# Optimization experiments

Hardware: AMD Instinct MI355X
Metric: run time of the kernel (lower is better)

## Reference

```python
import math
import jax, jax.numpy as jnp
from jax import lax
import numpy as np

D_MODEL = 1024
BATCH = 4
SEQ = 4096
DEPTH = 2

PLE_DIM = 256
HEAD_DIM = 64
ROPE_THETA = 10000.0
Q_BLOCK = 128
NEG = -1e30
BIG = 1e30
EPS = 1e-6
H_A = 8
W_A = H_A * HEAD_DIM
FORGET_BIAS_MEAN = 4.0
H_B = 8
G_B = 2
W_B = H_B * HEAD_DIM
KV_B = G_B * HEAD_DIM
L_CMP = 32
CMP_STRIDE = 16
CMP_HIDDEN = 256
L_SEL = 64
TOP_N = 16
SEL_Q_BLOCK = 64
WINDOW = 512
H_C = 4
DH_C = HEAD_DIM
W_C = H_C * 2 * DH_C
N_BRANCH = 3
SPLIT_SIZES = (W_A, W_A, W_A, H_A, W_A,
               W_B, KV_B, KV_B, KV_B, KV_B, KV_B, KV_B, 3 * H_B, W_B,
               2 * H_C * DH_C, 2 * H_C * DH_C, W_C, W_C,
               N_BRANCH * D_MODEL)
N_IN = sum(SPLIT_SIZES)


def rmsnorm(x, g):
    xf = x.astype(jnp.float32)
    y = xf * lax.rsqrt(jnp.mean(xf * xf, axis=-1, keepdims=True) + EPS)
    return (y * g.astype(jnp.float32)).astype(x.dtype)


def rope(t, positions):
    half = t.shape[-1] // 2
    inv_freq = ROPE_THETA ** (-jnp.arange(half, dtype=jnp.float32) / half)
    ang = positions.astype(jnp.float32)[:, :, None, None] * inv_freq
    cos, sin = jnp.cos(ang), jnp.sin(ang)
    tf = t.astype(jnp.float32)
    t1, t2 = tf[..., :half], tf[..., half:]
    return jnp.concatenate([t1 * cos - t2 * sin, t2 * cos + t1 * sin], axis=-1).astype(t.dtype)


def split_cols(proj):
    points = np.cumsum(np.array(SPLIT_SIZES))[:-1].tolist()
    return jnp.split(proj, points, axis=-1)


def forgetting_attention(q, k, v, logf):
    B, S, H, Dh = q.shape
    nb = S // Q_BLOCK
    scale = Dh ** -0.5
    c = jnp.cumsum(logf, axis=1)
    c_keys = c.transpose(0, 2, 1)
    q_blocks = q.reshape(B, nb, Q_BLOCK, H, Dh).transpose(1, 0, 2, 3, 4)
    c_blocks = c.reshape(B, nb, Q_BLOCK, H).transpose(1, 0, 3, 2)
    kpos = jnp.arange(S)

    def block(args):
        n, qi, ci = args
        s = jnp.einsum('bqhd,bkhd->bhqk', qi, k, preferred_element_type=jnp.float32) * scale
        s = s + ci[..., None] - c_keys[:, :, None, :]
        qpos = n * Q_BLOCK + jnp.arange(Q_BLOCK)
        mask = kpos[None, :] <= qpos[:, None]
        prob = jax.nn.softmax(jnp.where(mask, s, NEG), axis=-1)
        return jnp.einsum('bhqk,bkhd->bqhd', prob.astype(v.dtype), v)

    out = lax.map(block, (jnp.arange(nb), q_blocks, c_blocks))
    return out.transpose(1, 0, 2, 3, 4).reshape(B, S, H, Dh)


def compress_blocks(t, pe, w1, b1, w2):
    B, S, G, Dh = t.shape
    n_c = (S - L_CMP) // CMP_STRIDE + 1
    idx = jnp.arange(n_c)[:, None] * CMP_STRIDE + jnp.arange(L_CMP)[None, :]
    blocks = t[:, idx] + pe[None, None, :, None, :]
    flat = blocks.transpose(0, 1, 3, 2, 4).reshape(B, n_c, G, L_CMP * Dh)
    hid = jax.nn.silu(flat @ w1 + b1)
    return hid @ w2


def nsa_attention(q, q_rot, k_cmp, v_cmp, k_sel, v_sel, k_win, v_win, gates):
    B, S, H, Dh = q.shape
    G = k_sel.shape[2]
    hpg = H // G
    scale = Dh ** -0.5
    n_c = k_cmp.shape[1]
    n_sel = S // L_SEL
    top_n = min(TOP_N, n_sel)
    t = jnp.arange(S)

    qg = q.reshape(B, S, G, hpg, Dh)
    s_c = jnp.einsum('bsghd,bcgd->bghsc', qg, k_cmp, preferred_element_type=jnp.float32) * scale
    c_end = jnp.arange(n_c) * CMP_STRIDE + L_CMP - 1
    mask_c = c_end[None, :] <= t[:, None]
    p_c = jax.nn.softmax(jnp.where(mask_c, s_c, NEG), axis=-1) * mask_c
    o_cmp = jnp.einsum('bghsc,bcgd->bsghd', p_c.astype(v_cmp.dtype), v_cmp).reshape(B, S, H, Dh)

    c_start = jnp.arange(n_c) * CMP_STRIDE
    j_start = jnp.arange(n_sel) * L_SEL
    cover = ((c_start[:, None] < j_start[None, :] + L_SEL)
             & (c_start[:, None] + L_CMP > j_start[None, :])).astype(jnp.float32)
    imp = jnp.einsum('bghsc,cj->bgsj', p_c, cover)
    jj = jnp.arange(n_sel)[None, :]
    tb = (t // L_SEL)[:, None]
    valid = jj <= tb
    forced = (jj == 0) | (jj == tb) | (jj == tb - 1)
    score = jnp.where(forced, BIG, jnp.where(valid, imp, -BIG))
    _, sel_idx = lax.top_k(score, top_n)

    ks_blk = k_sel.reshape(B, n_sel, L_SEL, G, Dh).transpose(0, 3, 1, 2, 4)
    vs_blk = v_sel.reshape(B, n_sel, L_SEL, G, Dh).transpose(0, 3, 1, 2, 4)
    nqb = S // SEL_Q_BLOCK
    q_sb = q_rot.reshape(B, nqb, SEL_Q_BLOCK, G, hpg, Dh).transpose(1, 0, 3, 2, 4, 5)
    idx_sb = sel_idx.reshape(B, G, nqb, SEL_Q_BLOCK, top_n).transpose(2, 0, 1, 3, 4)
    bi = jnp.arange(B)[:, None, None, None]
    gi = jnp.arange(G)[None, :, None, None]

    def sel_block(args):
        n, qi, ii = args
        kg = ks_blk[bi, gi, ii]
        vg = vs_blk[bi, gi, ii]
        s = jnp.einsum('bgqhd,bgqnld->bghqnl', qi, kg, preferred_element_type=jnp.float32) * scale
        kpos = ii[..., None] * L_SEL + jnp.arange(L_SEL)
        qpos = n * SEL_Q_BLOCK + jnp.arange(SEL_Q_BLOCK)
        mask = kpos <= qpos[None, None, :, None, None]
        s = jnp.where(mask[:, :, None], s, NEG).reshape(B, G, hpg, SEL_Q_BLOCK, top_n * L_SEL)
        prob = jax.nn.softmax(s, axis=-1).reshape(B, G, hpg, SEL_Q_BLOCK, top_n, L_SEL)
        return jnp.einsum('bghqnl,bgqnld->bqghd', prob.astype(vg.dtype), vg)

    o_sel = lax.map(sel_block, (jnp.arange(nqb), q_sb, idx_sb))
    o_sel = o_sel.transpose(1, 0, 2, 3, 4, 5).reshape(B, S, H, Dh)

    kw_pad = jnp.pad(k_win, ((0, 0), (WINDOW, 0), (0, 0), (0, 0)))
    vw_pad = jnp.pad(v_win, ((0, 0), (WINDOW, 0), (0, 0), (0, 0)))
    nwb = S // Q_BLOCK
    q_wb = q_rot.reshape(B, nwb, Q_BLOCK, G, hpg, Dh).transpose(1, 0, 2, 3, 4, 5)
    ii_ = jnp.arange(Q_BLOCK)[:, None]
    jw = jnp.arange(Q_BLOCK + WINDOW)[None, :]
    band = (jw > ii_) & (jw <= ii_ + WINDOW)

    def win_block(args):
        n, qi = args
        kk = lax.dynamic_slice_in_dim(kw_pad, n * Q_BLOCK, Q_BLOCK + WINDOW, axis=1)
        vv = lax.dynamic_slice_in_dim(vw_pad, n * Q_BLOCK, Q_BLOCK + WINDOW, axis=1)
        s = jnp.einsum('bqghd,bkgd->bghqk', qi, kk, preferred_element_type=jnp.float32) * scale
        mask = band & (n * Q_BLOCK + jw - WINDOW >= 0)
        prob = jax.nn.softmax(jnp.where(mask, s, NEG), axis=-1)
        return jnp.einsum('bghqk,bkgd->bqghd', prob.astype(vv.dtype), vv)

    o_win = lax.map(win_block, (jnp.arange(nwb), q_wb))
    o_win = o_win.transpose(1, 0, 2, 3, 4, 5).reshape(B, S, H, Dh)

    return gates[..., 0:1] * o_cmp + gates[..., 1:2] * o_sel + gates[..., 2:3] * o_win


def differential_attention(q, k, v, lam, lam_init, subln_g):
    B, S, H, _, Dh = q.shape
    nb = S // Q_BLOCK
    scale = Dh ** -0.5
    q_blocks = q.reshape(B, nb, Q_BLOCK, H, 2, Dh).transpose(1, 0, 2, 3, 4, 5)
    kpos = jnp.arange(S)

    def block(args):
        n, qi = args
        s = jnp.einsum('bqhmd,bkhmd->bhmqk', qi, k, preferred_element_type=jnp.float32) * scale
        qpos = n * Q_BLOCK + jnp.arange(Q_BLOCK)
        mask = kpos[None, :] <= qpos[:, None]
        prob = jax.nn.softmax(jnp.where(mask, s, NEG), axis=-1)
        w = prob[:, :, 0] - lam * prob[:, :, 1]
        return jnp.einsum('bhqk,bkhe->bqhe', w.astype(v.dtype), v)

    out = lax.map(block, (jnp.arange(nb), q_blocks))
    out = out.transpose(1, 0, 2, 3, 4).reshape(B, S, H, 2 * Dh)
    return rmsnorm(out, subln_g) * (1.0 - lam_init)


def setup_inputs(seed: int = 0) -> dict:
    key = jax.random.key(seed)
    ks = jax.random.split(key, 24)
    f32 = jnp.float32

    def nrm(k, shape, scale):
        return jax.random.normal(k, shape, f32) * scale

    x = nrm(ks[0], (BATCH, SEQ, D_MODEL), 1.0)
    p = nrm(ks[1], (DEPTH, BATCH, SEQ, PLE_DIM), 1.0)
    offset = jax.random.randint(ks[2], (BATCH, 1), 0, 1024, dtype=jnp.int32)
    positions = offset + jnp.arange(SEQ, dtype=jnp.int32)[None, :]
    return {
        'x': x,
        'p': p,
        'positions': positions,
        'norm_g': 1.0 + nrm(ks[3], (DEPTH, D_MODEL), 0.02),
        'w_in': nrm(ks[4], (DEPTH, D_MODEL, N_IN), D_MODEL ** -0.5),
        'b_forget': FORGET_BIAS_MEAN + nrm(ks[5], (DEPTH, H_A), 0.5),
        'cmp_pe_k': nrm(ks[6], (DEPTH, L_CMP, HEAD_DIM), 0.1),
        'cmp_w1_k': nrm(ks[7], (DEPTH, L_CMP * HEAD_DIM, CMP_HIDDEN), (L_CMP * HEAD_DIM) ** -0.5),
        'cmp_b1_k': nrm(ks[8], (DEPTH, CMP_HIDDEN), 0.01),
        'cmp_w2_k': nrm(ks[9], (DEPTH, CMP_HIDDEN, HEAD_DIM), CMP_HIDDEN ** -0.5),
        'cmp_pe_v': nrm(ks[10], (DEPTH, L_CMP, HEAD_DIM), 0.1),
        'cmp_w1_v': nrm(ks[11], (DEPTH, L_CMP * HEAD_DIM, CMP_HIDDEN), (L_CMP * HEAD_DIM) ** -0.5),
        'cmp_b1_v': nrm(ks[12], (DEPTH, CMP_HIDDEN), 0.01),
        'cmp_w2_v': nrm(ks[13], (DEPTH, CMP_HIDDEN, HEAD_DIM), CMP_HIDDEN ** -0.5),
        'diff_lam': nrm(ks[14], (DEPTH, 4, DH_C), 0.1),
        'diff_subln_g': 1.0 + nrm(ks[15], (DEPTH, 2 * DH_C), 0.02),
        'w_br_a': nrm(ks[16], (DEPTH, W_A, D_MODEL), W_A ** -0.5),
        'w_br_b': nrm(ks[17], (DEPTH, W_B, D_MODEL), W_B ** -0.5),
        'w_br_c': nrm(ks[18], (DEPTH, W_C, D_MODEL), W_C ** -0.5),
        'w_out': nrm(ks[19], (DEPTH, D_MODEL, D_MODEL), D_MODEL ** -0.5),
        'w_ple': nrm(ks[20], (DEPTH, PLE_DIM, D_MODEL), PLE_DIM ** -0.5),
        'w_ple_gate': nrm(ks[21], (DEPTH, D_MODEL, D_MODEL), D_MODEL ** -0.5),
        'final_g': 1.0 + nrm(ks[22], (D_MODEL,), 0.02),
    }


def reference(x, p, positions, norm_g, w_in, b_forget, cmp_pe_k, cmp_w1_k, cmp_b1_k, cmp_w2_k,
              cmp_pe_v, cmp_w1_v, cmp_b1_v, cmp_w2_v, diff_lam, diff_subln_g,
              w_br_a, w_br_b, w_br_c, w_out, w_ple, w_ple_gate, final_g):
    B, S, D = x.shape
    for i in range(DEPTH):
        h = rmsnorm(x, norm_g[i])
        proj = jnp.einsum('bsd,dn->bsn', h, w_in[i])
        (qa, ka, va, fa, za,
         qb, kcb, vcb, ksb, vsb, kwb, vwb, gb, zb,
         qc, kc, vc, zc, mg) = split_cols(proj)

        logf = jax.nn.log_sigmoid(fa.astype(jnp.float32) + b_forget[i].astype(jnp.float32))
        ya = forgetting_attention(qa.reshape(B, S, H_A, HEAD_DIM), ka.reshape(B, S, H_A, HEAD_DIM),
                                  va.reshape(B, S, H_A, HEAD_DIM), logf)
        ya = ya.reshape(B, S, W_A) * jax.nn.silu(za)

# ... rest of the reference not shown
```

## Files before the change

### kernel.hip

```cpp
#include <hip/hip_runtime.h>
#include <hip/hip_cooperative_groups.h>
#include <cstdio>
#include <cstdint>

typedef unsigned short bf16;
typedef short bf16x8 __attribute__((ext_vector_type(8)));
typedef float f32x4 __attribute__((ext_vector_type(4)));
typedef float f32x16 __attribute__((ext_vector_type(16)));
typedef unsigned u32x4 __attribute__((ext_vector_type(4)));
typedef unsigned u32x2 __attribute__((ext_vector_type(2)));

constexpr int BATCH = 4, SEQ = 4096, DM = 1024, M = BATCH * SEQ, DEPTH = 2, NIN = 8992, NP = 6144;
constexpr float EPS = 1e-6f;
constexpr float LOG2E = 1.4426950408889634f;
constexpr float C2 = 0.125f * LOG2E;
constexpr size_t MiB = 1u << 20;
constexpr size_t OFF_CTL = 0;
constexpr size_t OFF_WIN = 1 * MiB, OFF_WMG = 13 * MiB, OFF_WBR = 19 * MiB, OFF_CW1 = 22 * MiB, OFF_CW2 = 24 * MiB, OFF_CB1 = 24 * MiB + 128 * 1024;
constexpr size_t OFF_WOUT = 25 * MiB, OFF_WPG = 29 * MiB, OFF_WPL = 33 * MiB;
constexpr size_t OFF_XB = 34 * MiB, OFF_ZA = 66 * MiB, OFF_ZB = 82 * MiB, OFF_ZC = 98 * MiB;
constexpr size_t OFF_COS = 114 * MiB, OFF_SIN = 116 * MiB, OFF_PB = 118 * MiB;
constexpr size_t OFF_LOGF = 134 * MiB, OFF_CF = 134 * MiB + 512 * 1024, OFF_GATES = 135 * MiB, OFF_SSP = 136 * MiB + 512 * 1024;
constexpr size_t OFF_KCMP = 136 * MiB + 768 * 1024, OFF_VCMP = 137 * MiB, OFF_SELM = 137 * MiB + 256 * 1024;
constexpr size_t OFF_QA = 139 * MiB, OFF_KA = 155 * MiB, OFF_VA = 171 * MiB, OFF_QB = 187 * MiB, OFF_QC = 203 * MiB, OFF_KC = 219 * MiB, OFF_VC = 235 * MiB;
// ... 439 lines not shown
                case T_KC: run<T_KC>(acc, row0, col0); break;
                case T_VC: run<T_VC>(acc, row0, col0); break;
                case T_ZC: run<T_ZC>(acc, row0, col0); break;
                default: run<T_SPECIAL>(acc, row0, col0); break;
            }
        } else if constexpr (KIND == EPI_GATE3 || KIND == EPI_BR3) {
            EpiFast<KIND> t = *this; t.E.gi = u.pn >> 2;
            t.template run<0>(acc, (u.pm & 63) * 256 + wr * 64 + fr, (u.pn & 3) * 256 + wc * 32 + 8 * fq);
        } else run<0>(acc, row0, col0);
    }
};
struct ChainOrder {
    int pm, pn4, rowmul;
    __device__ __forceinline__ void init(int G, int c, int rowmul_) { pg8::StaticOrder S0; S0.init(M, 1024, G, c); pg8::Unit u0; S0.next(0, u0); pm = u0.pm; pn4 = u0.pn; rowmul = rowmul_; }
    __device__ __forceinline__ bool next(int i, pg8::Unit& u) const { if (i >= 3) return false; u.pm = pm + 64 * i * rowmul; u.pn = 4 * i + pn4; return true; }
    __device__ __forceinline__ void a_ready(const pg8::Unit&) const {}
    __device__ __forceinline__ void done(const pg8::Unit&) const {}
};
#define FAST_GEMM(KIND, Aptr, Bptr, N_, K_, ALIGN) do { pg8::Gemm g_{(const pg8::bf16_t*)(Aptr), (const pg8::bf16_t*)(Bptr), M, (N_), (K_)}; pg8::StaticOrder S_; S_.init(M, (N_), (int)gridDim.x, (int)blockIdx.x); \
        EpiFast<KIND> Ep_{E}; pg8::gemm_phase<EpiFast<KIND>, pg8::StaticOrder, ALIGN, true>((PG8_LAS unsigned char*)lds, g_, S_, Ep_); } while (0)

#define LAS __attribute__((address_space(3)))
typedef short s16x4 __attribute__((ext_vector_type(4)));
typedef short v4i16_t __attribute__((ext_vector_type(4)));
typedef LAS const char* lds_cptr;
constexpr int A_KRING = 0, A_VRING = 49152, A_CFRING = 98304, A_MISC = 104448;
constexpr int A_SLOT = 16384;
constexpr int A_IMP = A_MISC, A_SELM = A_MISC + 16384, A_UMASK = A_SELM + 512, A_SEQ = A_UMASK + 16, A_WQ = A_SEQ + 80;
__device__ __forceinline__ void glds16(const void* gsrc, unsigned lds_dst) { unsigned keep;
    asm volatile("s_mov_b32 %0, m0\n\ts_mov_b32 m0, %2\n\ts_nop 0\n\tglobal_load_lds_dwordx4 %1, off\n\ts_mov_b32 m0, %0" : "=&s"(keep) : "v"(gsrc), "s"(lds_dst) : "memory"); }
__device__ __forceinline__ void glds4(const void* gsrc, unsigned lds_dst) { unsigned keep;
    asm volatile("s_mov_b32 %0, m0\n\ts_mov_b32 m0, %2\n\ts_nop 0\n\tglobal_load_lds_dword %1, off\n\ts_mov_b32 m0, %0" : "=&s"(keep) : "v"(gsrc), "s"(lds_dst) : "memory"); }
#define A_WAIT_BAR(N) asm volatile("s_waitcnt vmcnt(" #N ") lgkmcnt(0)\n\ts_barrier" ::: "memory")
__device__ __forceinline__ s16x4 vtr(lds_cptr p) { return __builtin_bit_cast(s16x4, __builtin_amdgcn_ds_read_tr16_b64_v4i16((LAS v4i16_t*)p)); }
__device__ __forceinline__ unsigned cvtpk(float lo, float hi) { typedef float f2 __attribute__((ext_vector_type(2))); typedef __bf16 b2 __attribute__((ext_vector_type(2))); f2 v = {lo, hi}; b2 b = __builtin_convertvector(v, b2); return __builtin_bit_cast(unsigned, b); }
__device__ __forceinline__ int crow(int r, int hi) { return (r & 3) + 8 * (r >> 2) + 4 * hi; }

template <int NDB> struct FlashSt { f32x16 o[NDB]; float m, l; };
template <int NDB> __device__ __forceinline__ void flash_init(FlashSt<NDB>& st) {
#pragma unroll
    for (int i = 0; i < NDB; ++i)
#pragma unroll
        for (int r = 0; r < 16; ++r) st.o[i][r] = 0.f;
    st.m = -1e30f; st.l = 0.f;
}
template <int NDB> __device__ __forceinline__ void flash_init3(FlashSt<NDB>& st) { flash_init<NDB>(st); st.m = 0.f; }
__device__ __forceinline__ void qk_tile(f32x16& p0, f32x16& p1, lds_cptr kslot, const bf16x8 (&qf)[4], int r32, int hi) {
    const lds_cptr kb = kslot + hi * 1024 + r32 * 16;
    bf16x8 ka[4], kc[4];
#pragma unroll
    for (int d0 = 0; d0 < 4; ++d0) { ka[d0] = *(const LAS bf16x8*)(kb + d0 * 2048); kc[d0] = *(const LAS bf16x8*)(kb + d0 * 2048 + 512); }
#pragma unroll
    for (int d0 = 0; d0 < 4; ++d0) {
        p0 = __builtin_amdgcn_mfma_f32_32x32x16_bf16(ka[d0], qf[d0], p0, 0, 0, 0);
        p1 = __builtin_amdgcn_mfma_f32_32x32x16_bf16(kc[d0], qf[d0], p1, 0, 0, 0);
    }
}
__device__ __forceinline__ float xhalf_max(float a) {
    auto rr = __builtin_amdgcn_permlane32_swap(__float_as_uint(a), __float_as_uint(a), false, false);
    return fmaxf(__uint_as_float(rr[0]), __uint_as_float(rr[1]));
}
__device__ __forceinline__ float rowmax32(const f32x16& p0, const f32x16& p1) {
    float a = fmaxf(p0[0], p1[0]);
#pragma unroll
    for (int r = 1; r < 16; ++r) a = fmaxf(a, fmaxf(p0[r], p1[r]));
    return xhalf_max(a);
// ... 100 lines not shown
    float o; asm("v_max_f32_e32 %0, %1, %2" : "=v"(o) : "v"(__uint_as_float(rr[0])), "v"(__uint_as_float(rr[1]))); return o;
}
constexpr float FA_THR = 8.f;
template <int NDB> __device__ __forceinline__ bool flash_update3(FlashSt<NDB>& st, f32x16& p0, f32x16& p1, unsigned vaddr) {
    VFr vf; v_issue<0>(vf, vaddr);
    asm volatile("s_nop 15\n\ts_nop 7" : "+v"(p0), "+v"(p1));
    const float rm = rowmax32_asm(p0, p1);
    bool moved = false;
    if (__builtin_expect(__builtin_amdgcn_ballot_w64(rm > FA_THR) != 0ull, 0)) {
        const float dl = fmaxf(rm, 0.f), f = __builtin_amdgcn_exp2f(-dl);
        st.m += dl; st.l *= f;
#pragma unroll
        for (int r = 0; r < 16; ++r) { p0[r] -= dl; p1[r] -= dl; }
#pragma unroll
        for (int db = 0; db < NDB; ++db)
#pragma unroll
            for (int r = 0; r < 16; ++r) st.o[db][r] *= f;
        moved = true;
    }
    float ls = 0.f;
#pragma unroll
    for (int r = 0; r < 16; ++r) { p0[r] = __builtin_amdgcn_exp2f(p0[r]); p1[r] = __builtin_amdgcn_exp2f(p1[r]); ls += p0[r] + p1[r]; }
    st.l += ls;
    bf16x8 pf[4]; pack_p(pf, p0, p1);
    LGKM_WAIT0();
    pv2(st.o[0], st.o[1], vf, pf);
    if constexpr (NDB == 4) { v_issue<2>(vf, vaddr); LGKM_WAIT0(); pv2(st.o[2], st.o[3], vf, pf); }
    return moved;
}
__device__ __forceinline__ void pv_only2(f32x16 (&o)[2], unsigned vaddr, const f32x16& p0, const f32x16& p1) {
    VFr vf; v_issue<0>(vf, vaddr); bf16x8 pf[4]; pack_p(pf, p0, p1); LGKM_WAIT0(); pv2(o[0], o[1], vf, pf);
}

__device__ __forceinline__ void fox_unit(unsigned char* lds, unsigned char* ws, int bh, int qb, int dry = 0) {
    int tid_o = threadIdx.x; asm volatile("" : "+v"(tid_o));
    const int tid = tid_o, lane = tid & 63, wid = __builtin_amdgcn_readfirstlane(tid >> 6), r32 = lane & 31, hi = lane >> 5;
    const unsigned lds0 = (unsigned)(uintptr_t)lds;
    const lds_cptr L = (lds_cptr)lds;
    const int qrow = 256 * qb + 32 * wid + r32, wrow0 = 256 * qb + 32 * wid;
    const int NTl = 4 * (qb + 1);
    const char* Kg = (const char*)(ws + OFF_KA) + (size_t)bh * 524288 + wid * 1024 + lane * 16;
    const char* Vg = (const char*)(ws + OFF_VA) + (size_t)bh * 524288 + wid * 1024 + lane * 16;
    const char* Cg = (const char*)(ws + OFF_CF) + (size_t)bh * 16384 + lane * 4;
    const unsigned kdst = (unsigned)__builtin_amdgcn_readfirstlane(lds0 + A_KRING + wid * 1024), vdst = (unsigned)__builtin_amdgcn_readfirstlane(lds0 + A_VRING + wid * 1024),
                   cdst = (unsigned)__builtin_amdgcn_readfirstlane(lds0 + A_CFRING + wid * 256);
#define FOX_DMA(t, slot) do { glds16(Kg + (size_t)(t) * 8192, kdst + (slot) * A_SLOT); glds16(Vg + (size_t)(t) * 8192, vdst + (slot) * A_SLOT); glds4(Cg + (size_t)(t) * 256, cdst + (slot) * 2048); } while (0)
    asm volatile("s_waitcnt vmcnt(0)" ::: "memory");
    FOX_DMA(0, 0); FOX_DMA(1, 1);
    bf16x8 qf[4];
    { const bf16* Q = (const bf16*)(ws + OFF_QA) + ((size_t)bh * 4096 + qrow) * 64 + 8 * hi;
#pragma unroll
      for (int d0 = 0; d0 < 4; ++d0) qf[d0] = *(const bf16x8*)(Q + 16 * d0); }
    FlashSt<2> st; flash_init3<2>(st);
    const int vb = lane_vbase(lane);
    const unsigned kaddr0 = lds0 + A_KRING + hi * 1024 + r32 * 16, vaddr0 = lds0 + A_VRING + vb;
    asm volatile("" : "+v"(qf[0]), "+v"(qf[1]), "+v"(qf[2]), "+v"(qf[3]));
    asm volatile("s_waitcnt vmcnt(0)" ::: "memory");
    asm volatile("s_barrier" ::: "memory");
    int slot = 0;
    for (int t = 0; t < NTl; ++t) {
        const int s2 = (slot >= 1) ? slot - 1 : 2;
        if (t + 2 < NTl) FOX_DMA(t + 2, s2);
        if (64 * t <= wrow0 + 31 && dry != 4) {
            f32x16 p0, p1;
            { const unsigned ca = lds0 + A_CFRING + slot * 2048 + wid * 256 + 16 * hi; f32x4 c0, c1, c2, c3, c4, c5, c6, c7;
              DSR128(c0, ca, 0); DSR128(c1, ca, 32); DSR128(c2, ca, 64); DSR128(c3, ca, 96); DSR128(c4, ca, 128); DSR128(c5, ca, 160); DSR128(c6, ca, 192); DSR128(c7, ca, 224);
              LGKM_WAIT0();
              p0 = __builtin_shufflevector(__builtin_shufflevector(c0, c1, 0, 1, 2, 3, 4, 5, 6, 7), __builtin_shufflevector(c2, c3, 0, 1, 2, 3, 4, 5, 6, 7), 0, 1, 2, 3, 4, 5, 6, 7, 8, 9, 10, 11, 12, 13, 14, 15);
              p1 = __builtin_shufflevector(__builtin_shufflevector(c4, c5, 0, 1, 2, 3, 4, 5, 6, 7), __builtin_shufflevector(c6, c7, 0, 1, 2, 3, 4, 5, 6, 7), 0, 1, 2, 3, 4, 5, 6, 7, 8, 9, 10, 11, 12, 13, 14, 15);
              p0 = p0 - st.m; p1 = p1 - st.m; }
            qk_tile2(p0, p1, kaddr0 + slot * A_SLOT, qf);
            if (64 * t + 63 > wrow0) {
                const int kb = 64 * t + 4 * hi;
#pragma unroll
                for (int r = 0; r < 16; ++r) { const int kv = kb + (r & 3) + 8 * (r >> 2); if (kv > qrow) p0[r] = -INFINITY; if (kv + 32 > qrow) p1[r] = -INFINITY; }
            }
            if (dry != 3) (void)flash_update3<2>(st, p0, p1, vaddr0 + slot * A_SLOT); else { st.o[0] += p0; st.o[1] += p1; }
        }
        if (dry == 2) { asm volatile("s_waitcnt lgkmcnt(0)\n\ts_barrier" ::: "memory"); } else if (t + 2 < NTl) { A_WAIT_BAR(3); } else { A_WAIT_BAR(0); }
        slot = (slot == 2) ? 0 : slot + 1;
    }
#undef FOX_DMA
    const float lt = st.l + __shfl_xor(st.l, 32), il = 1.f / lt;
    const int b = bh >> 3, h = bh & 7;
    bf16* Y = (bf16*)(ws + OFF_ZA) + (size_t)(b * 4096 + qrow) * 512 + h * 64;
    bf16* Yd = dry ? (bf16*)(ws + OFF_SELM) + (tid * 64) : Y;
#pragma unroll
    for (int db = 0; db < 2; ++db)
#pragma unroll
        for (int rq = 0; rq < 4; ++rq) { bf16* yp = Y + 32 * db + 8 * rq + 4 * hi; bf16* yo = Yd + 32 * db + 8 * rq + 4 * hi; const u32x2 z = *(const u32x2*)yp;
            const float z0 = __uint_as_float(z.x << 16), z1 = __uint_as_float(z.x & 0xffff0000u), z2 = __uint_as_float(z.y << 16), z3 = __uint_as_float(z.y & 0xffff0000u);
            u32x2 o; o.x = pk2(st.o[db][4 * rq] * il * z0, st.o[db][4 * rq + 1] * il * z1); o.y = pk2(st.o[db][4 * rq + 2] * il * z2, st.o[db][4 * rq + 3] * il * z3);
            *(u32x2*)yo = o; }
}

__device__ __forceinline__ void diff_unit(unsigned char* lds, unsigned char* ws, int bhc, int qb, const float* subg, float lam, float lam_init, bool dry = false) {
    int tid_o = threadIdx.x; asm volatile("" : "+v"(tid_o));
    const int tid = tid_o, lane = tid & 63, wid = __builtin_amdgcn_readfirstlane(tid >> 6), r32 = lane & 31, hi = lane >> 5;
    const int map = wid >> 2, wl = wid & 3;
    const unsigned lds0 = (unsigned)(uintptr_t)lds;
    const lds_cptr L = (lds_cptr)lds;
    const int b = bhc >> 2, hc = bhc & 3;
    const int qrow = 128 * qb + 32 * wl + r32, wrow0 = 128 * qb + 32 * wl;
    const int NTl = 2 * (qb + 1);
    const char* Kg = (const char*)(ws + OFF_KC) + (size_t)(b * 8 + hc * 2) * 524288 + wid * 1024 + lane * 16;
    const char* Vg = (const char*)(ws + OFF_VC) + (size_t)bhc * 1048576 + wid * 1024 + lane * 16;
    const unsigned kdst = (unsigned)__builtin_amdgcn_readfirstlane(lds0 + A_KRING + wid * 1024), vdst = (unsigned)__builtin_amdgcn_readfirstlane(lds0 + A_VRING + wid * 1024);
#define DIFF_DMA(t, slot) do { glds16(Kg + (size_t)(t) * 8192, kdst + (slot) * A_SLOT); glds16(Kg + 524288 + (size_t)(t) * 8192, kdst + (slot) * A_SLOT + 8192); \
        glds16(Vg + (size_t)(t) * 16384, vdst + (slot) * A_SLOT); glds16(Vg + (size_t)(t) * 16384 + 8192, vdst + (slot) * A_SLOT + 8192); } while (0)
    asm volatile("s_waitcnt vmcnt(0)" ::: "memory");
    DIFF_DMA(0, 0); DIFF_DMA(1, 1);
    bf16x8 qf[4];
    { const bf16* Q = (const bf16*)(ws + OFF_QC) + ((size_t)(b * 8 + hc * 2 + map) * 4096 + qrow) * 64 + 8 * hi;
#pragma unroll
      for (int d0 = 0; d0 < 4; ++d0) qf[d0] = *(const bf16x8*)(Q + 16 * d0); }
    FlashSt<4> st; flash_init3<4>(st);
    f32x16 negm;
#pragma unroll
    for (int r = 0; r < 16; ++r) negm[r] = 0.f;
    const int vb = lane_vbase(lane);
    const unsigned kaddr0 = lds0 + A_KRING + map * 8192 + hi * 1024 + r32 * 16, vaddr0 = lds0 + A_VRING + vb;
    asm volatile("" : "+v"(qf[0]), "+v"(qf[1]), "+v"(qf[2]), "+v"(qf[3]));
    asm volatile("s_waitcnt vmcnt(0)" ::: "memory");
    asm volatile("s_barrier" ::: "memory");
    int slot = 0;
    for (int t = 0; t < NTl; ++t) {
        const int s2 = (slot >= 1) ? slot - 1 : 2;
        if (t + 2 < NTl) DIFF_DMA(t + 2, s2);
        if (64 * t <= wrow0 + 31) {
            f32x16 p0 = negm, p1 = negm;
            qk_tile2(p0, p1, kaddr0 + slot * A_SLOT, qf);
            if (64 * t + 63 > wrow0) {
                const int kb = 64 * t + 4 * hi;
#pragma unroll
                for (int r = 0; r < 16; ++r) { const int kv = kb + (r & 3) + 8 * (r >> 2); if (kv > qrow) p0[r] = -INFINITY; if (kv + 32 > qrow) p1[r] = -INFINITY; }
            }
            if (flash_update3<4>(st, p0, p1, vaddr0 + slot * A_SLOT)) {
#pragma unroll
                for (int r = 0; r < 16; ++r) negm[r] = -st.m; }
        }
        if (t + 2 < NTl) { A_WAIT_BAR(4); } else { A_WAIT_BAR(0); }
        slot = (slot == 2) ? 0 : slot + 1;
    }
#undef DIFF_DMA
    const float lt = st.l + __shfl_xor(st.l, 32), il = 1.f / lt;
    LAS float* stage = (LAS float*)lds + wl * 4096 + r32;
    if (map == 1) {
#pragma unroll
        for (int db = 0; db < 4; ++db)
#pragma unroll
            for (int r = 0; r < 16; ++r) stage[(32 * db + crow(r, hi)) * 32] = st.o[db][r] * il;
    }
    asm volatile("s_waitcnt lgkmcnt(0)\n\ts_barrier" ::: "memory");
    if (map == 0) {
        float ss = 0.f;
#pragma unroll
        for (int db = 0; db < 4; ++db)
// ... 24 lines not shown
    asm volatile("s_waitcnt vmcnt(0)" ::: "memory");
    { const int j0 = __builtin_amdgcn_readfirstlane((int)seq[0]); NSA_DMA(j0, 0); if (n > 1) { const int j1 = __builtin_amdgcn_readfirstlane((int)seq[1]); NSA_DMA(j1, 1); } }
    A_WAIT_BAR(0);
    int slot = 0;
    f32x16 negm;
#pragma unroll
    for (int r = 0; r < 16; ++r) negm[r] = 0.f;
    for (int i = 0; i < n; ++i) {
        const int s2 = (slot >= 1) ? slot - 1 : 2;
        if (i + 2 < n) { const int j2 = __builtin_amdgcn_readfirstlane((int)seq[i + 2]); NSA_DMA(j2, s2); }
        const int j = __builtin_amdgcn_readfirstlane((int)seq[i]);
        f32x16 p0 = negm, p1 = negm;
        qk_tile2(p0, p1, lds0r + A_KRING + hi * 1024 + r32 * 16 + slot * A_SLOT, qf);
        if (j == tb) {
#pragma unroll
            for (int r = 0; r < 16; ++r) { const int kv = 4 * hi + (r & 3) + 8 * (r >> 2); if (kv > qloc) p0[r] = -INFINITY; if (kv + 32 > qloc) p1[r] = -INFINITY; }
        } else if (MODE == 0) {
            const bool sel = (((j < 32) ? (selLo >> j) : (selHi >> (j - 32))) & 1u) != 0u;
            if (!sel) {
#pragma unroll
                for (int r = 0; r < 16; ++r) { p0[r] = -INFINITY; p1[r] = -INFINITY; } }
        } else if (j == tb - 8) {
#pragma unroll
            for (int r = 0; r < 16; ++r) { const int kv = 4 * hi + (r & 3) + 8 * (r >> 2); if (kv <= qloc) p0[r] = -INFINITY; if (kv + 32 <= qloc) p1[r] = -INFINITY; }
        }
        if (flash_update3<2>(st, p0, p1, lds0r + A_VRING + vb + slot * A_SLOT)) {
#pragma unroll
            for (int r = 0; r < 16; ++r) negm[r] = -st.m; }
        if (i + 2 < n) { A_WAIT_BAR(2); } else { A_WAIT_BAR(0); }
        slot = (slot == 2) ? 0 : slot + 1;
    }
#undef NSA_DMA
}
__device__ __forceinline__ void nsa_unit(unsigned char* lds, unsigned char* ws, int bg, int tb, bool dry = false) {
    int tid_o = threadIdx.x; asm volatile("" : "+v"(tid_o));
    const int tid = tid_o, lane = tid & 63, wid = __builtin_amdgcn_readfirstlane(tid >> 6), r32 = lane & 31, hi = lane >> 5;
    const unsigned lds0 = (unsigned)(uintptr_t)lds;
    const lds_cptr L = (lds_cptr)lds;
    const int b = bg >> 1, g = bg & 1, h = 4 * g + (wid >> 1), qloc = 32 * (wid & 1) + r32, t = 64 * tb + qloc, row = b * 4096 + t;
    const unsigned kdst = (unsigned)__builtin_amdgcn_readfirstlane(lds0 + A_KRING + wid * 1024), vdst = (unsigned)__builtin_amdgcn_readfirstlane(lds0 + A_VRING + wid * 1024);
    const int vb = lane_vbase(lane);
    LAS float* imp0 = (LAS float*)(L + 32768);
    LAS float* imp1 = (LAS float*)(L + 81920);
    LAS unsigned* selm = (LAS unsigned*)(L + N_SELM);
    LAS unsigned* umask = (LAS unsigned*)(L + N_UMASK);
    const int nvmax = 4 * tb + 3, nct = (nvmax + 63) >> 6;
    asm volatile("s_waitcnt vmcnt(0)" ::: "memory");
    { const char* Kc = (const char*)(ws + OFF_KCMP) + (size_t)bg * 32768 + wid * 1024 + lane * 16; const char* Vc = (const char*)(ws + OFF_VCMP) + (size_t)bg * 32768 + wid * 1024 + lane * 16;
      for (int ct = 0; ct < nct; ++ct) { glds16(Kc + ct * 8192, kdst + ct * 8192); glds16(Vc + ct * 8192, vdst + ct * 8192); } }
    bf16x8 qf[4];
    const bf16* Qp = (const bf16*)(ws + OFF_QB) + ((size_t)(b * 8 + h) * 4096 + t) * 64 + 8 * hi;
#pragma unroll
    for (int d0 = 0; d0 < 4; ++d0) qf[d0] = *(const bf16x8*)(Qp + 16 * d0);
    const float* gt = (const float*)(ws + OFF_GATES) + (size_t)row * 24 + (h & 7) * 3;
    float g0 = gt[0], g1 = gt[1], g2 = gt[2];
    asm volatile("" : "+v"(qf[0]), "+v"(qf[1]), "+v"(qf[2]), "+v"(qf[3]), "+v"(g0), "+v"(g1), "+v"(g2));
    A_WAIT_BAR(0);
    const int nv = (t >= 31) ? ((t - 31) >> 4) + 1 : 0;
    f32x16 y[2];
    {
        float m = -1e30f, l = 0.f;
        for (int ct = 0; ct < nct; ++ct) {
            f32x16 p0, p1;
#pragma unroll
            for (int r = 0; r < 16; ++r) { p0[r] = 0.f; p1[r] = 0.f; }
            qk_tile2(p0, p1, lds0 + A_KRING + hi * 1024 + r32 * 16 + ct * 8192, qf);
            const int cb = 64 * ct + 4 * hi;
#pragma unroll
            for (int r = 0; r < 16; ++r) { const int c = cb + (r & 3) + 8 * (r >> 2); if (c >= nv) p0[r] = -INFINITY; if (c + 32 >= nv) p1[r] = -INFINITY; }
            const float rm = rowmax32(p0, p1), mn = fmaxf(m, rm);
            float ls = 0.f;
#pragma unroll
            for (int r = 0; r < 16; ++r) ls += __builtin_amdgcn_exp2f(p0[r] - mn) + __builtin_amdgcn_exp2f(p1[r] - mn);
            l = l * __builtin_amdgcn_exp2f(m - mn) + ls; m = mn;
        }
        const float lt = l + __shfl_xor(l, 32), il = lt > 0.f ? 1.f / lt : 0.f;
        f32x16 oc[2];
#pragma unroll
        for (int r = 0; r < 16; ++r) { oc[0][r] = 0.f; oc[1][r] = 0.f; }
        float carry = 0.f;
        LAS float* ih = ((wid >> 1) == 0 ? imp0 : imp1 + ((wid >> 1) - 1) * 4096) + qloc * 64;
        const int isw = qloc ^ (hi << 5);
        for (int ct = 0; ct < nct; ++ct) {
            f32x16 p0, p1;
#pragma unroll
            for (int r = 0; r < 16; ++r) { p0[r] = 0.f; p1[r] = 0.f; }
            qk_tile2(p0, p1, lds0 + A_KRING + hi * 1024 + r32 * 16 + ct * 8192, qf);
            const int cb = 64 * ct + 4 * hi;
#pragma unroll
            for (int r = 0; r < 16; ++r) { const int c = cb + (r & 3) + 8 * (r >> 2);
// ... 156 lines not shown
#pragma unroll
        for (int e = 0; e < 4; ++e) { float sum = 0.f;
#pragma unroll
            for (int w = 0; w < 8; ++w) sum += part[(w * 64 + 4 * d4 + e) * 32 + row];
            o[e] = (cc < 255) ? sum : 0.f; }
        bf16* dst = (bf16*)(ws + (kv ? OFF_VCMP : OFF_KCMP)) + (size_t)bg * 16384 + (kv ? vtile_off(cc, 4 * d4) : ktile_off(cc, 4 * d4));
        store_bf<4>(dst, o);
    }
    __syncthreads();
}
__device__ __forceinline__ void cumsum_unit(unsigned char* lds, unsigned char* ws, int bh) {
    int tid_o = threadIdx.x; asm volatile("" : "+v"(tid_o));
    const int tid = tid_o, lane = tid & 63, wid = tid >> 6, b = bh >> 3, h = bh & 7;
    const float* lf = (const float*)(ws + OFF_LOGF) + ((size_t)(b * 4096 + 8 * tid)) * 8 + h;
    float v[8]; float s = 0.f;
#pragma unroll
    for (int i = 0; i < 8; ++i) { s += lf[i * 8]; v[i] = s; }
    float incl = s;
#pragma unroll
    for (int of = 1; of < 64; of <<= 1) { const float t = __shfl_up(incl, of); if (lane >= of) incl += t; }
    LAS float* wsum = (LAS float*)lds;
    __syncthreads();
    if (lane == 63) wsum[wid] = incl;
    __syncthreads();
    float base = incl - s;
    for (int w = 0; w < wid; ++w) base += wsum[w];
    float* cf = (float*)(ws + OFF_CF) + (size_t)bh * 4096 + 8 * tid;
    f32x4 o0 = {-(base + v[0]), -(base + v[1]), -(base + v[2]), -(base + v[3])}, o1 = {-(base + v[4]), -(base + v[5]), -(base + v[6]), -(base + v[7])};
    *(f32x4*)cf = o0; *(f32x4*)(cf + 4) = o1;
    __syncthreads();
}

constexpr size_t OFF_BAR = OFF_CTL + 131072;
constexpr int LDS_BARST = 131072 + 64;
#define XB_TMO      128
#define XB_XCNT(j)  (256  + 64 * (j))
#define XB_XSUB(j)  (1280 + 64 * (j))
#define XB_XGEN(j)  (2304 + 64 * (j))
#define XB_TOP      3328
#define XB_TOPGEN   3392
#define XCD_BAR_WORDS 3456
#define XB_SPIN_CAP (1u << 18)

__device__ __forceinline__ unsigned xb_ld(unsigned* p)              { return __hip_atomic_load(p, __ATOMIC_RELAXED, __HIP_MEMORY_SCOPE_AGENT); }
__device__ __forceinline__ unsigned xb_add(unsigned* p, unsigned v) { return __hip_atomic_fetch_add(p, v, __ATOMIC_RELAXED, __HIP_MEMORY_SCOPE_AGENT); }
__device__ __forceinline__ unsigned xb_xcc_id() { return (unsigned)__builtin_amdgcn_s_getreg((3 << 11) | 20) & 0xFu; }
#define XB_SPIN(cond, bar) do { unsigned _sp = 0; while (cond) { __builtin_amdgcn_s_sleep(1); \
    if ((++_sp & 255u) == 0u) { if (xb_ld(&(bar)[XB_TMO])) break; if (_sp > XB_SPIN_CAP) { atomicAdd(&(bar)[XB_TMO], 1u); break; } } } } while (0)

struct XcdBarrier {
    unsigned* bar; unsigned x;
    volatile LAS unsigned* st;
};

__device__ __forceinline__ XcdBarrier xcd_barrier_post(unsigned* bar, volatile LAS unsigned* st) {
    XcdBarrier b; b.bar = bar; b.x = xb_xcc_id(); b.st = st;
    if (threadIdx.x == 0) (void)xb_add(&bar[XB_XCNT(b.x)], 1u);
    return b;
}
__device__ __forceinline__ void xcd_barrier_complete(unsigned* bar, unsigned x, unsigned& nloc, unsigned& nx) {
    const unsigned G = gridDim.x * gridDim.y * gridDim.z;
    unsigned sum, cnt, mine, sp = 0u;
    for (;;) {
        sum = 0u; cnt = 0u; mine = 0u;
#pragma unroll
        for (unsigned j = 0; j < 16; ++j) { const unsigned c = xb_ld(&bar[XB_XCNT(j)]); sum += c; cnt += (c > 0u) ? 1u : 0u; mine = (j == x) ? c : mine; }
// ... 171 lines not shown
    }
    }
#endif
    for (int l = 0; l < DEPTH; ++l) {
        const float* wl = I_w_in + (size_t)l * 1024 * NIN; const float* ng = I_norm_g + l * 1024;
#if DO_PRO
        for (int rep_ = 0; rep_ <= REP_PRO; ++rep_) {
        { OPAQUE_TID(); float (*tile)[65] = (float (*)[65])(lds + (tid >> 8) * 64 * 65 * 4);
          const int njobs = 2952 + (l == 0 ? 1152 : 0);
          for (int it_ = 0; it_ * (int)gridDim.x * 2 < njobs; ++it_) {
              int j = (it_ * (int)gridDim.x + (int)blockIdx.x) * 2 + (tid >> 8); const bool active = j < njobs;
              const float* src = wl; int ld = NIN, K = 1024, mode = 1, bx = 0, by = 0; bf16* dst = (bf16*)(ws + OFF_WIN); const float* ks = ng;
              if (j < 1536) { bx = j % 96; by = j / 96; }
              else if (j < 2304) { j -= 1536; bx = j % 48; by = j / 48; src = wl + 5920; mode = 0; dst = (bf16*)(ws + OFF_WMG); }
              else if (j < 2688) { j -= 2304; const int i = j >> 7, r = j & 127; bx = r & 15; by = r >> 4; src = (const float*)KIN(16 + i) + (size_t)l * 512 * 1024; ld = 1024; K = 512; mode = 0; dst = (bf16*)(ws + OFF_WBR) + (size_t)i * 1024 * 512; ks = nullptr; }
              else if (j < 2944) { j -= 2688; const int kv = j >> 7, r = j & 127; bx = r & 3; by = r >> 2; src = (kv ? I_w1_v : I_w1_k) + (size_t)l * 2048 * 256; ld = 256; K = 2048; mode = 3; dst = (bf16*)(ws + OFF_CW1) + (size_t)kv * 256 * 2048; ks = nullptr; }
              else if (j < 2952) { j -= 2944; const int kv = j >> 2; by = j & 3; src = (kv ? I_w2_v : I_w2_k) + (size_t)l * 256 * 64; ld = 64; K = 256; mode = kv ? 0 : 2; dst = (bf16*)(ws + OFF_CW2) + (size_t)kv * 64 * 256; ks = nullptr; }
              else { j -= 2952; const int ll = j / 576, r = j % 576; ld = 1024; mode = 0; ks = nullptr;
                  if (r < 256) { bx = r & 15; by = r >> 4; src = I_w_out + (size_t)ll * 1024 * 1024; dst = (bf16*)(ws + OFF_WOUT) + (size_t)ll * 1024 * 1024; }
                  else if (r < 512) { const int r2 = r - 256; bx = r2 & 15; by = r2 >> 4; src = I_w_pg + (size_t)ll * 1024 * 1024; dst = (bf16*)(ws + OFF_WPG) + (size_t)ll * 1024 * 1024; }
                  else { const int r2 = r - 512; bx = r2 & 15; by = r2 >> 4; src = I_w_ple + (size_t)ll * 256 * 1024; K = 256; dst = (bf16*)(ws + OFF_WPL) + (size_t)ll * 1024 * 256; } }
              conv_tile(active, tile, tid & 255, src, ld, K, dst, ks, mode, bx, by);
          } }
        { OPAQUE_TID(); if (blockIdx.x >= 64 && blockIdx.x < 96 && tid < 256) d_cb1_part(blockIdx.x - 64, tid, I_pe_k + l * 2048, I_w1_k + (size_t)l * 2048 * 256, I_pe_v + l * 2048, I_w1_v + (size_t)l * 2048 * 256, ws); }
        }
#endif
        if (l == 0) grid.sync(); else GSYNC();
        EpiCtx E{ws, I_b_forget + l * 8, l == 0 ? I_x : X, X, 0};
#if DO_INPROJ
        { OPAQUE_TID(); if (blockIdx.x == 0) d_cb1_sum(tid, I_b1_k + l * 256, I_b1_v + l * 256, ws); }
        for (int rep_ = 0; rep_ <= REP_INPROJ; ++rep_) { FAST_GEMM(EPI_INPROJ, ws + OFF_XB, ws + OFF_WIN, NP, 1024, true); }
#endif
        GSYNC();
#if DO_P2
        for (int rep_ = 0; rep_ <= REP_P2; ++rep_) {
        for (int u = blockIdx.x; u < 160; u += gridDim.x) { if (u < 128) compress_unit(lds, ws, u >> 6, (u >> 3) & 7, u & 7); else cumsum_unit(lds, ws, u - 128); }
        }
#endif
        GSYNC();
#if DO_ATTN
        for (int rep_ = (REP_FOX ? 1 : 0); rep_ >= 0; --rep_) for (int u = blockIdx.x; u < 512; u += gridDim.x) fox_unit(lds, ws, u & 31, u < 256 ? 15 - (u >> 5) : (u >> 5) - 8, rep_ > 0 ? REP_FOX : 0);
        __syncthreads();
        { const float lam = ((const float*)(ws + OFF_CTL))[CTL_LAM + l], lam_init = 0.8f - 0.6f * expf(-0.3f * (float)l);
          for (int rep_ = REP_DIFF; rep_ >= 0; --rep_) for (int u = blockIdx.x; u < 512; u += gridDim.x) diff_unit(lds, ws, u & 15, u < 256 ? 31 - (u >> 4) : (u >> 4) - 16, I_subln + l * 128, lam, lam_init, rep_ > 0); }
        __syncthreads();
        for (int rep_ = REP_NSA; rep_ >= 0; --rep_) for (int u = blockIdx.x; u < 512; u += gridDim.x) nsa_unit(lds, ws, u & 7, u < 256 ? 63 - (u >> 3) : (u >> 3) - 32, rep_ > 0);
#endif
        GSYNC();
#if DO_GATEBR
        for (int rep_ = 0; rep_ <= REP_GATEBR; ++rep_) {
        { pg8::Gemm g_{(const pg8::bf16_t*)(ws + OFF_XB), (const pg8::bf16_t*)(ws + OFF_WMG), M, 3072, 1024}; ChainOrder S_; S_.init((int)gridDim.x, (int)blockIdx.x, 0);
          EpiFast<EPI_GATE3> Ep_{E}; pg8::gemm_phase<EpiFast<EPI_GATE3>, ChainOrder, true, true>((PG8_LAS unsigned char*)lds, g_, S_, Ep_); }
        { pg8::Gemm g_{(const pg8::bf16_t*)(ws + OFF_ZA), (const pg8::bf16_t*)(ws + OFF_WBR), 3 * M, 3072, 512}; ChainOrder S_; S_.init((int)gridDim.x, (int)blockIdx.x, 1);
          EpiFast<EPI_BR3> Ep_{E}; pg8::gemm_phase<EpiFast<EPI_BR3>, ChainOrder, true, true>((PG8_LAS unsigned char*)lds, g_, S_, Ep_); }
        }
#endif
        GSYNC();
#if DO_OUT
        for (int rep_ = 0; rep_ <= (l == 0 ? REP_OUT : 0); ++rep_) FAST_GEMM(EPI_OUT, (const bf16*)(ws + OFF_MERGED), (const bf16*)(ws + OFF_WOUT) + (size_t)l * 1024 * 1024, 1024, 1024, false);
#endif
        GSYNC();
#if DO_PLE
        for (int rep_ = 0; rep_ <= REP_U; ++rep_) FAST_GEMM(EPI_U, (const bf16*)(ws + OFF_PB) + (size_t)l * M * 256, (const bf16*)(ws + OFF_WPL) + (size_t)l * 1024 * 256, 1024, 256, false);
        FAST_GEMM(EPI_PLE, (const bf16*)(ws + OFF_X1B), (const bf16*)(ws + OFF_WPG) + (size_t)l * 1024 * 1024, 1024, 1024, false);
#endif
        GSYNC();
#if DO_TAIL
        for (int rep_ = 0; rep_ < 10 * REP_SYNC; ++rep_) GSYNC();
        for (int rep_ = 0; rep_ <= REP_SUMSQ; ++rep_) { if (l + 1 < DEPTH) VRUN(256, M / 4, d_sumsq(vb, vt, X, ws)); }
#endif
    }
#if DO_TAIL
    VRUN(256, M / 4, d_final(vb, vt, X, I_final_g));
#endif
}
#undef I_x
#undef I_p
#undef I_pos
#undef I_norm_g
// ... 40 lines not shown
```

Measured before the change: 2.238 ms.

## Replace static attention loops and P2 barrier with atomic work queue

```diff
diff --git a/kernel.hip b/kernel.hip
--- a/kernel.hip
+++ b/kernel.hip
@@ -495,6 +495,9 @@
 __device__ __forceinline__ void glds4(const void* gsrc, unsigned lds_dst) { unsigned keep;
     asm volatile("s_mov_b32 %0, m0\n\ts_mov_b32 m0, %2\n\ts_nop 0\n\tglobal_load_lds_dword %1, off\n\ts_mov_b32 m0, %0" : "=&s"(keep) : "v"(gsrc), "s"(lds_dst) : "memory"); }
 #define A_WAIT_BAR(N) asm volatile("s_waitcnt vmcnt(" #N ") lgkmcnt(0)\n\ts_barrier" ::: "memory")
+constexpr int LDS_QSLOT = 131072 + 128;
+#define Q_TAKE(qn, qc) unsigned qn = 0u; if (tid == 0) qn = __hip_atomic_fetch_add((qc), 1u, __ATOMIC_RELAXED, __HIP_MEMORY_SCOPE_AGENT)
+#define Q_PARK(qn) do { if (tid == 0) *(volatile LAS unsigned*)((LAS unsigned char*)lds + LDS_QSLOT) = qn; } while (0)
 __device__ __forceinline__ s16x4 vtr(lds_cptr p) { return __builtin_bit_cast(s16x4, __builtin_amdgcn_ds_read_tr16_b64_v4i16((LAS v4i16_t*)p)); }
 __device__ __forceinline__ unsigned cvtpk(float lo, float hi) { typedef float f2 __attribute__((ext_vector_type(2))); typedef __bf16 b2 __attribute__((ext_vector_type(2))); f2 v = {lo, hi}; b2 b = __builtin_convertvector(v, b2); return __builtin_bit_cast(unsigned, b); }
 __device__ __forceinline__ int crow(int r, int hi) { return (r & 3) + 8 * (r >> 2) + 4 * hi; }
@@ -661,7 +664,7 @@
     VFr vf; v_issue<0>(vf, vaddr); bf16x8 pf[4]; pack_p(pf, p0, p1); LGKM_WAIT0(); pv2(o[0], o[1], vf, pf);
 }
 
-__device__ __forceinline__ void fox_unit(unsigned char* lds, unsigned char* ws, int bh, int qb, int dry = 0) {
+__device__ __forceinline__ void fox_unit(unsigned char* lds, unsigned char* ws, int bh, int qb, unsigned* qc, int dry = 0) {
     int tid_o = threadIdx.x; asm volatile("" : "+v"(tid_o));
     const int tid = tid_o, lane = tid & 63, wid = __builtin_amdgcn_readfirstlane(tid >> 6), r32 = lane & 31, hi = lane >> 5;
     const unsigned lds0 = (unsigned)(uintptr_t)lds;
@@ -683,9 +686,11 @@
     FlashSt<2> st; flash_init3<2>(st);
     const int vb = lane_vbase(lane);
     const unsigned kaddr0 = lds0 + A_KRING + hi * 1024 + r32 * 16, vaddr0 = lds0 + A_VRING + vb;
-    asm volatile("" : "+v"(qf[0]), "+v"(qf[1]), "+v"(qf[2]), "+v"(qf[3]));
+    Q_TAKE(qn, qc);
+    asm volatile("" : "+v"(qf[0]), "+v"(qf[1]), "+v"(qf[2]), "+v"(qf[3]), "+v"(qn));
     asm volatile("s_waitcnt vmcnt(0)" ::: "memory");
     asm volatile("s_barrier" ::: "memory");
+    Q_PARK(qn);
     int slot = 0;
     for (int t = 0; t < NTl; ++t) {
         const int s2 = (slot >= 1) ? slot - 1 : 2;
@@ -723,7 +728,7 @@
             *(u32x2*)yo = o; }
 }
 
-__device__ __forceinline__ void diff_unit(unsigned char* lds, unsigned char* ws, int bhc, int qb, const float* subg, float lam, float lam_init, bool dry = false) {
+__device__ __forceinline__ void diff_unit(unsigned char* lds, unsigned char* ws, int bhc, int qb, const float* subg, float lam, float lam_init, unsigned* qc, bool dry = false) {
     int tid_o = threadIdx.x; asm volatile("" : "+v"(tid_o));
     const int tid = tid_o, lane = tid & 63, wid = __builtin_amdgcn_readfirstlane(tid >> 6), r32 = lane & 31, hi = lane >> 5;
     const int map = wid >> 2, wl = wid & 3;
@@ -749,9 +754,11 @@
     for (int r = 0; r < 16; ++r) negm[r] = 0.f;
     const int vb = lane_vbase(lane);
     const unsigned kaddr0 = lds0 + A_KRING + map * 8192 + hi * 1024 + r32 * 16, vaddr0 = lds0 + A_VRING + vb;
-    asm volatile("" : "+v"(qf[0]), "+v"(qf[1]), "+v"(qf[2]), "+v"(qf[3]));
+    Q_TAKE(qn, qc);
+    asm volatile("" : "+v"(qf[0]), "+v"(qf[1]), "+v"(qf[2]), "+v"(qf[3]), "+v"(qn));
     asm volatile("s_waitcnt vmcnt(0)" ::: "memory");
     asm volatile("s_barrier" ::: "memory");
+    Q_PARK(qn);
     int slot = 0;
     for (int t = 0; t < NTl; ++t) {
         const int s2 = (slot >= 1) ? slot - 1 : 2;
@@ -842,7 +849,7 @@
     }
 #undef NSA_DMA
 }
-__device__ __forceinline__ void nsa_unit(unsigned char* lds, unsigned char* ws, int bg, int tb, bool dry = false) {
+__device__ __forceinline__ void nsa_unit(unsigned char* lds, unsigned char* ws, int bg, int tb, unsigned* qc, bool dry = false) {
     int tid_o = threadIdx.x; asm volatile("" : "+v"(tid_o));
     const int tid = tid_o, lane = tid & 63, wid = __builtin_amdgcn_readfirstlane(tid >> 6), r32 = lane & 31, hi = lane >> 5;
     const unsigned lds0 = (unsigned)(uintptr_t)lds;
@@ -864,8 +871,10 @@
     for (int d0 = 0; d0 < 4; ++d0) qf[d0] = *(const bf16x8*)(Qp + 16 * d0);
     const float* gt = (const float*)(ws + OFF_GATES) + (size_t)row * 24 + (h & 7) * 3;
     float g0 = gt[0], g1 = gt[1], g2 = gt[2];
-    asm volatile("" : "+v"(qf[0]), "+v"(qf[1]), "+v"(qf[2]), "+v"(qf[3]), "+v"(g0), "+v"(g1), "+v"(g2));
+    Q_TAKE(qn, qc);
+    asm volatile("" : "+v"(qf[0]), "+v"(qf[1]), "+v"(qf[2]), "+v"(qf[3]), "+v"(g0), "+v"(g1), "+v"(g2), "+v"(qn));
     A_WAIT_BAR(0);
+    Q_PARK(qn);
     const int nv = (t >= 31) ? ((t - 31) >> 4) + 1 : 0;
     f32x16 y[2];
     {
@@ -1088,6 +1097,7 @@
 }
 
 constexpr size_t OFF_BAR = OFF_CTL + 131072;
+constexpr size_t OFF_Q = OFF_CTL + 0x28000;
 constexpr int LDS_BARST = 131072 + 64;
 #define XB_TMO      128
 #define XB_XCNT(j)  (256  + 64 * (j))
@@ -1325,19 +1335,32 @@
         for (int rep_ = 0; rep_ <= REP_INPROJ; ++rep_) { FAST_GEMM(EPI_INPROJ, ws + OFF_XB, ws + OFF_WIN, NP, 1024, true); }
 #endif
         GSYNC();
-#if DO_P2
-        for (int rep_ = 0; rep_ <= REP_P2; ++rep_) {
-        for (int u = blockIdx.x; u < 160; u += gridDim.x) { if (u < 128) compress_unit(lds, ws, u >> 6, (u >> 3) & 7, u & 7); else cumsum_unit(lds, ws, u - 128); }
+#if DO_ATTN
+        { OPAQUE_TID();
+          unsigned* qc = (unsigned*)(ws + OFF_Q) + 64 * l; unsigned* p2c = (unsigned*)(ws + OFF_Q) + 64 * (2 + l);
+          const float lam = ((const float*)(ws + OFF_CTL))[CTL_LAM + l], lam_init = 0.8f - 0.6f * expf(-0.3f * (float)l);
+          if (tid == 0) *(volatile LAS unsigned*)((LAS unsigned char*)lds + LDS_QSLOT) = xb_add(qc, 1u);
+          bool p2seen = false;
+          for (;;) {
+              __syncthreads();
+              const int u = __builtin_amdgcn_readfirstlane((int)*(volatile LAS unsigned*)((LAS unsigned char*)lds + LDS_QSLOT));
+              if (u >= 1696) break;
+              if (u < 160) {
+                  if (u < 128) compress_unit(lds, ws, u >> 6, (u >> 3) & 7, u & 7); else cumsum_unit(lds, ws, u - 128);
+                  asm volatile("s_waitcnt vmcnt(0)" ::: "memory");
+                  __syncthreads();
+                  if (tid == 0) { __builtin_amdgcn_fence(__ATOMIC_RELEASE, "agent"); asm volatile("s_waitcnt vmcnt(0)" ::: "memory"); (void)xb_add(p2c, 1u);
+                                  *(volatile LAS unsigned*)((LAS unsigned char*)lds + LDS_QSLOT) = xb_add(qc, 1u); }
+              } else if (u < 672) { const int v = u - 160; diff_unit(lds, ws, v & 15, 31 - (v >> 4), I_subln + l * 128, lam, lam_init, qc); }
+              else {
+                  if (!p2seen) {
+                      if (tid == 0) { XB_SPIN(xb_ld(p2c) < 160u, xbar.bar); __builtin_amdgcn_fence(__ATOMIC_ACQUIRE, "agent"); asm volatile("s_waitcnt vmcnt(0)" ::: "memory"); }
+                      __syncthreads(); p2seen = true; }
+                  const int w = u - 672, qb = 15 - (w >> 6), r = w & 63;
+                  if (r < 32) fox_unit(lds, ws, r, qb, qc); else nsa_unit(lds, ws, (r - 32) & 7, 4 * qb + 3 - ((r - 32) >> 3), qc);
+              }
+          }
         }
-#endif
-        GSYNC();
-#if DO_ATTN
-        for (int rep_ = (REP_FOX ? 1 : 0); rep_ >= 0; --rep_) for (int u = blockIdx.x; u < 512; u += gridDim.x) fox_unit(lds, ws, u & 31, u < 256 ? 15 - (u >> 5) : (u >> 5) - 8, rep_ > 0 ? REP_FOX : 0);
-        __syncthreads();
-        { const float lam = ((const float*)(ws + OFF_CTL))[CTL_LAM + l], lam_init = 0.8f - 0.6f * expf(-0.3f * (float)l);
-          for (int rep_ = REP_DIFF; rep_ >= 0; --rep_) for (int u = blockIdx.x; u < 512; u += gridDim.x) diff_unit(lds, ws, u & 15, u < 256 ? 31 - (u >> 4) : (u >> 4) - 16, I_subln + l * 128, lam, lam_init, rep_ > 0); }
-        __syncthreads();
-        for (int rep_ = REP_NSA; rep_ >= 0; --rep_) for (int u = blockIdx.x; u < 512; u += gridDim.x) nsa_unit(lds, ws, u & 7, u < 256 ? 63 - (u >> 3) : (u >> 3) - 32, rep_ > 0);
 #endif
         GSYNC();
 #if DO_GATEBR
```

After: 2.218 ms. No clear change (-0.9%).
